# Performance work log

Measured on AMD Instinct MI355X. Metric: run time of the kernel, lower is better.

The kernel has to match this reference:

```python
import jax, jax.numpy as jnp
from jax import lax
import numpy as np

D_MODEL = 1024
BATCH = 16
SEQ = 2048
DEPTH = 1

N_MOD = 6
NORM_EPS = 1e-6
RWKV_HEAD_DIM = 64
RWKV_HEADS = D_MODEL // RWKV_HEAD_DIM
RWKV_WIDTH = RWKV_HEADS * RWKV_HEAD_DIM
DECAY_LORA = 64
A_LORA = 64
GATE_LORA = 128
RWKV_GN_EPS = 64e-5
RWKV_COLS = 3 * RWKV_WIDTH + DECAY_LORA + A_LORA + GATE_LORA
ATTN_GROUPS = ((128, 1), (512, 4), (2048, 16))
N_GROUPS = len(ATTN_GROUPS)
HEADS_PER_GROUP = 4
ATTN_HEAD_DIM = 64
ATTN_WIDTH = N_GROUPS * HEADS_PER_GROUP * ATTN_HEAD_DIM
ATTN_OUT_WIDTH = HEADS_PER_GROUP * ATTN_HEAD_DIM
ROPE_DIM = ATTN_HEAD_DIM // 4
ROPE_THETA = 500000.0
IN_SPLITS = (RWKV_COLS, ATTN_WIDTH, ATTN_WIDTH, ATTN_WIDTH, D_MODEL, D_MODEL)
IN_COLS = sum(IN_SPLITS)
PEER_HEADS = 8
PEER_N_KEYS = 128
PEER_N_EXPERTS = PEER_N_KEYS * PEER_N_KEYS
PEER_QUERY_DIM = 256
PEER_HALF = PEER_QUERY_DIM // 2
PEER_TOPK = 16
PEER_CHUNK = 128


def _split(z, sizes):
    offs = np.cumsum(sizes)[:-1].tolist()
    return jnp.split(z, offs, axis=-1)


def rmsnorm(x, g):
    xf = x.astype(jnp.float32)
    y = xf * lax.rsqrt(jnp.mean(xf * xf, axis=-1, keepdims=True) + NORM_EPS)
    return (y * g.astype(jnp.float32)).astype(x.dtype)


def modulate(n, shift, scale):
    return n * (1 + scale[:, None, :]) + shift[:, None, :]


def partial_rope(x, pos):
    half = ROPE_DIM // 2
    inv = ROPE_THETA ** (-jnp.arange(half, dtype=jnp.float32) / half)
    ang = pos.astype(jnp.float32)[:, None] * inv[None, :]
    bshape = (pos.shape[0],) + (1,) * (x.ndim - 3) + (half,)
    cos, sin = jnp.cos(ang).reshape(bshape), jnp.sin(ang).reshape(bshape)
    xf = x.astype(jnp.float32)
    x1, x2, xp = xf[..., :half], xf[..., half:ROPE_DIM], xf[..., ROPE_DIM:]
    out = jnp.concatenate([x1 * cos - x2 * sin, x2 * cos + x1 * sin, xp], axis=-1)
    return out.astype(x.dtype)


def wkv7_scan(r, w, k, v, a, b):
    B, S, H, N = r.shape
    xs = tuple(t.astype(jnp.float32).transpose(1, 0, 2, 3) for t in (r, w, k, v, a, b))

    def step(state, inp):
        r_t, w_t, k_t, v_t, a_t, b_t = inp
        sa = jnp.einsum('bhij,bhj->bhi', state, a_t)
        state = (state * w_t[:, :, None, :] + sa[..., None] * b_t[:, :, None, :]
                 + v_t[..., None] * k_t[:, :, None, :])
        return state, jnp.einsum('bhij,bhj->bhi', state, r_t)

    init = jnp.zeros((B, H, N, N), jnp.float32)
    _, ys = lax.scan(step, init, xs)
    return ys.transpose(1, 0, 2, 3)


def rwkv7_time_mix(z, rwkv_mu, w0, w2, a0, a2, g2, k_k, k_a, r_k, lnx_g, lnx_b):
    B, S, _ = z.shape
    H, N = RWKV_HEADS, RWKV_HEAD_DIM
    z_prev = jnp.pad(z, ((0, 0), (1, 0), (0, 0)))[:, :-1]
    z = z + (z_prev - z) * rwkv_mu
    r, k, v, wl, al, gl = _split(z, (RWKV_WIDTH, RWKV_WIDTH, RWKV_WIDTH, DECAY_LORA, A_LORA, GATE_LORA))
    w = -jax.nn.softplus(-(w0 + jnp.tanh(wl) @ w2)) - 0.5
    decay = jnp.exp(-jnp.exp(w.astype(jnp.float32)))
    a = jax.nn.sigmoid(a0 + al @ a2)
    g = jax.nn.sigmoid(gl) @ g2
    hv = lambda t: t.reshape(B, S, H, N)
    kk = hv(k * k_k).astype(jnp.float32)
    kk = kk / jnp.maximum(jnp.linalg.norm(kk, axis=-1, keepdims=True), 1e-12)
    k = k * (1 + (a - 1) * k_a)
    r_h, k_h, v_h, a_h = hv(r), hv(k), hv(v), hv(a)
    y = wkv7_scan(r_h, hv(decay), k_h, v_h, -kk, kk * a_h)
    mu = jnp.mean(y, axis=-1, keepdims=True)
    var = jnp.mean(jnp.square(y - mu), axis=-1, keepdims=True)
    y = (y - mu) * lax.rsqrt(var + RWKV_GN_EPS) * lnx_g.reshape(H, N) + lnx_b.reshape(H, N)
    y = y + jnp.sum(r_h * k_h * r_k, axis=-1, keepdims=True) * v_h
    return y.reshape(B, S, RWKV_WIDTH).astype(z.dtype) * g


def dilated_group_attention(q, k, v, window, dilation):
    B, S, H, hd = q.shape
    L = S // dilation
    blk = window // dilation
    nb = -(-L // blk)
    Lp = nb * blk

    def to_sub(t):
        t = t.reshape(B, L, dilation, H, hd).transpose(0, 2, 3, 1, 4)
        t = jnp.pad(t, ((0, 0), (0, 0), (0, 0), (0, Lp - L), (0, 0)))
        return t.reshape(B, dilation, H, nb, blk, hd).astype(jnp.float32)

    qb, kb, vb = to_sub(q), to_sub(k), to_sub(v)

    def band(t):
        prev = jnp.pad(t, ((0, 0), (0, 0), (0, 0), (1, 0), (0, 0), (0, 0)))[:, :, :, :-1]
        return jnp.concatenate([prev, t], axis=-2)

    kk, vv = band(kb), band(vb)
    s = jnp.einsum('bdhnqe,bdhnke->bdhnqk', qb, kk) * (hd ** -0.5)
    qi = jnp.arange(blk)[:, None]
    kj = jnp.arange(2 * blk)[None, :]
    dist = blk + qi - kj
    band_mask = (dist >= 0) & (dist <= blk)
    mask = band_mask[None] & ((jnp.arange(nb)[:, None, None] > 0) | (kj[None] >= blk))
    s = jnp.where(mask, s, -jnp.inf)
    lse = jax.nn.logsumexp(s, axis=-1)
    p = jnp.exp(s - lse[..., None])
    o = jnp.einsum('bdhnqk,bdhnke->bdhnqe', p, vv)
    o = o.reshape(B, dilation, H, Lp, hd)[:, :, :, :L].transpose(0, 3, 1, 2, 4).reshape(B, S, H, hd)
    lse = lse.reshape(B, dilation, H, Lp)[..., :L].transpose(0, 3, 1, 2).reshape(B, S, H)
    return o, lse


def dilated_attention(zq, zk, zv, q_norm_g, k_norm_g, pos):
    B, S, _ = zq.shape
    shp = (B, S, N_GROUPS, HEADS_PER_GROUP, ATTN_HEAD_DIM)
    q = partial_rope(rmsnorm(zq.reshape(shp), q_norm_g[:, None, :]), pos)
    k = partial_rope(rmsnorm(zk.reshape(shp), k_norm_g[:, None, :]), pos)
    v = zv.reshape(shp)
    outs, lses = [], []
    for gi, (win, dil) in enumerate(ATTN_GROUPS):
        o, l = dilated_group_attention(q[:, :, gi], k[:, :, gi], v[:, :, gi], win, dil)
        outs.append(o)
        lses.append(l)
    wts = jax.nn.softmax(jnp.stack(lses), axis=0)
    y = jnp.sum(wts[..., None] * jnp.stack(outs), axis=0)
    return y.reshape(B, S, ATTN_OUT_WIDTH).astype(zq.dtype)


def peer(u, peer_wq, peer_k1, peer_k2, peer_u, peer_v):
    B, S, D = u.shape
    q = (u @ peer_wq).reshape(B, S, PEER_HEADS, PEER_QUERY_DIM).astype(jnp.float32)
    s1 = jnp.einsum('bshe,ne->bshn', q[..., :PEER_HALF], peer_k1.astype(jnp.float32))
    s2 = jnp.einsum('bshe,ne->bshn', q[..., PEER_HALF:], peer_k2.astype(jnp.float32))
    v1, i1 = lax.top_k(s1, PEER_TOPK)
    v2, i2 = lax.top_k(s2, PEER_TOPK)
    cshape = (B, S, PEER_HEADS, PEER_TOPK * PEER_TOPK)
    cand = (v1[..., :, None] + v2[..., None, :]).reshape(cshape)
    cidx = (i1[..., :, None] * PEER_N_KEYS + i2[..., None, :]).reshape(cshape)
    top, sel = lax.top_k(cand, PEER_TOPK)
    idx = jnp.take_along_axis(cidx, sel, axis=-1)
    gate = jax.nn.softmax(top, axis=-1)
    n_chunks = (B * S) // PEER_CHUNK
    hk = PEER_HEADS * PEER_TOPK
    u_c = u.reshape(n_chunks, PEER_CHUNK, D)
    i_c = idx.reshape(n_chunks, PEER_CHUNK, hk)
    g_c = gate.reshape(n_chunks, PEER_CHUNK, hk)

    def chunk(args):
        uc, ic, gc = args
        ue = jnp.take(peer_u, ic, axis=0)
        act = jax.nn.gelu(jnp.einsum('cd,ced->ce', uc, ue).astype(jnp.float32), approximate=False)
        ve = jnp.take(peer_v, ic, axis=0)
        return jnp.einsum('ce,ced->cd', (gc * act).astype(ve.dtype), ve)

    out = lax.map(chunk, (u_c, i_c, g_c))
    return out.reshape(B, S, D).astype(u.dtype)


def _layer(x, c, pos, w_ada, b_ada, norm1_g, w_in, rwkv_mu, w0, w2, a0, a2, g2, k_k, k_a, r_k,
           lnx_g, lnx_b, q_norm_g, k_norm_g, w_br_rwkv, w_br_attn, w_out, norm2_g,
           peer_wq, peer_k1, peer_k2, peer_u, peer_v):
    mod = jax.nn.silu(c) @ w_ada + b_ada
    sh1, sc1, gt1, sh2, sc2, gt2 = jnp.split(mod, N_MOD, axis=-1)
    n1 = modulate(rmsnorm(x, norm1_g), sh1, sc1)
    z = n1 @ w_in
    z_rwkv, zq, zk, zv, z_gr, z_ga = _split(z, IN_SPLITS)
    y_r = rwkv7_time_mix(z_rwkv, rwkv_mu, w0, w2, a0, a2, g2, k_k, k_a, r_k, lnx_g, lnx_b)
    y_a = dilated_attention(zq, zk, zv, q_norm_g, k_norm_g, pos)
    merged = jax.nn.sigmoid(z_gr) * (y_r @ w_br_rwkv) + jax.nn.sigmoid(z_ga) * (y_a @ w_br_attn)
    h = x + gt1[:, None, :] * (merged @ w_out)
    n2 = modulate(rmsnorm(h, norm2_g), sh2, sc2)
    return h + gt2[:, None, :] * peer(n2, peer_wq, peer_k1, peer_k2, peer_u, peer_v)


def setup_inputs(seed: int = 0) -> dict:
    key = jax.random.key(seed)
    ks = iter(jax.random.split(key, 32))
    f32 = jnp.float32
    D, L = D_MODEL, DEPTH

    def nrm(shape, scale):
        return jax.random.normal(next(ks), shape, f32) * scale

    return {
        'x': nrm((BATCH, SEQ, D), 1.0),
        'c': nrm((BATCH, D), 1.0),
        'w_ada': nrm((L, D, N_MOD * D), 0.2 * D ** -0.5),
        'b_ada': nrm((L, N_MOD * D), 0.02),
        'norm1_g': 1.0 + nrm((L, D), 0.05),
        'w_in': nrm((L, D, IN_COLS), D ** -0.5),
        'rwkv_mu': jax.random.uniform(next(ks), (L, RWKV_COLS), f32, 0.05, 0.95),
        'w0': nrm((L, RWKV_WIDTH), 0.5) - 1.0,
        'w2': nrm((L, DECAY_LORA, RWKV_WIDTH), 0.5 * DECAY_LORA ** -0.5),
        'a0': nrm((L, RWKV_WIDTH), 0.3),
        'a2': nrm((L, A_LORA, RWKV_WIDTH), A_LORA ** -0.5),
        'g2': nrm((L, GATE_LORA, RWKV_WIDTH), GATE_LORA ** -0.5),
        'k_k': 0.85 + nrm((L, RWKV_WIDTH), 0.05),
        'k_a': 1.0 + nrm((L, RWKV_WIDTH), 0.05),
        'r_k': nrm((L, RWKV_HEADS, RWKV_HEAD_DIM), 0.1),
        'lnx_g': 1.0 + nrm((L, RWKV_WIDTH), 0.05),
        'lnx_b': nrm((L, RWKV_WIDTH), 0.02),
        'q_norm_g': 1.0 + nrm((L, N_GROUPS, ATTN_HEAD_DIM), 0.05),
        'k_norm_g': 1.0 + nrm((L, N_GROUPS, ATTN_HEAD_DIM), 0.05),
        'w_br_rwkv': nrm((L, RWKV_WIDTH, D), RWKV_WIDTH ** -0.5),
        'w_br_attn': nrm((L, ATTN_OUT_WIDTH, D), ATTN_OUT_WIDTH ** -0.5),
        'w_out': nrm((L, D, D), D ** -0.5),
        'norm2_g': 1.0 + nrm((L, D), 0.05),
        'peer_wq': nrm((L, D, PEER_HEADS * PEER_QUERY_DIM), D ** -0.5),
        'peer_k1': nrm((L, PEER_N_KEYS, PEER_HALF), PEER_HALF ** -0.5),
        'peer_k2': nrm((L, PEER_N_KEYS, PEER_HALF), PEER_HALF ** -0.5),
        'peer_u': nrm((L, PEER_N_EXPERTS, D), D ** -0.5),
        'peer_v': nrm((L, PEER_N_EXPERTS, D), PEER_HEADS ** -0.5),
    }


def reference(x, c, w_ada, b_ada, norm1_g, w_in, rwkv_mu, w0, w2, a0, a2, g2, k_k, k_a, r_k,
              lnx_g, lnx_b, q_norm_g, k_norm_g, w_br_rwkv, w_br_attn, w_out, norm2_g,
              peer_wq, peer_k1, peer_k2, peer_u, peer_v):
    pos = jnp.arange(x.shape[1], dtype=jnp.int32)
    h = x
    for l in range(DEPTH):
        h = _layer(h, c, pos, w_ada[l], b_ada[l], norm1_g[l], w_in[l], rwkv_mu[l], w0[l], w2[l],
# ... rest of the reference not shown
```

## Files before the change

### kernel.hip

```cpp
#include <hip/hip_runtime.h>
#include <hip/hip_cooperative_groups.h>
#include <cstdio>
#include <cstdint>
namespace cg = cooperative_groups;

#ifndef MULTI
#define MULTI 0
#endif
#ifndef DUP
#define DUP -1
#endif

typedef unsigned short u16;
using bf16x8 = __attribute__((ext_vector_type(8))) short;
using bf16x4 = __attribute__((ext_vector_type(4))) short;
using f32x4  = __attribute__((ext_vector_type(4))) float;
using u32x4  = __attribute__((ext_vector_type(4))) unsigned int;
using f32x2  = __attribute__((ext_vector_type(2))) float;

#define DEVINL __device__ __forceinline__

constexpr int T = 32768;
constexpr int SMEM_BYTES = 79872;

// ... 268 lines not shown
    *(int*)(dst + (size_t)(nt * 64 + n) * 1024 + kt * 64 + k4) = w;
    if (kt == 0 && k4 == 0) p.w_in_s[nt * 64 + n] = (am > 0.f) ? am * (1.f / 224.f) : 1.f;
  }
}

DEVINL void norm_rows_fp8(const Params& p) {
  const int lane = threadIdx.x & 63, wid = threadIdx.x >> 6;
  const int nw = gridDim.x * 4;
  unsigned char* dst = (unsigned char*)p.bufB;
  for (int row = blockIdx.x * 4 + wid; row < T; row += nw) {
    const float4* xr = (const float4*)(p.x + (size_t)row * 1024);
    float4 v[4];
    float ss = 0.f;
#pragma unroll
    for (int i = 0; i < 4; ++i) {
      v[i] = xr[i * 64 + lane];
      ss += v[i].x * v[i].x + v[i].y * v[i].y + v[i].z * v[i].z + v[i].w * v[i].w;
    }
    ss = wave_sum(ss);
    const float rstd = rsqrtf(ss * (1.f / 1024.f) + 1e-6f);
    const float* mb = p.mod + (row >> 11) * 6144;
    float o[16];
    float am = 0.f;
#pragma unroll
    for (int i = 0; i < 4; ++i) {
      int col = (i * 64 + lane) * 4;
      float4 gg = *(const float4*)(p.norm1_g + col);
      float4 sc = *(const float4*)(mb + 1024 + col);
      float4 sh = *(const float4*)(mb + col);
      o[i * 4 + 0] = v[i].x * rstd * gg.x * (1.f + sc.x) + sh.x;
      o[i * 4 + 1] = v[i].y * rstd * gg.y * (1.f + sc.y) + sh.y;
      o[i * 4 + 2] = v[i].z * rstd * gg.z * (1.f + sc.z) + sh.z;
      o[i * 4 + 3] = v[i].w * rstd * gg.w * (1.f + sc.w) + sh.w;
      am = fmaxf(am, fmaxf(fmaxf(fabsf(o[i * 4]), fabsf(o[i * 4 + 1])), fmaxf(fabsf(o[i * 4 + 2]), fabsf(o[i * 4 + 3]))));
    }
    am = wave_max(am);
    const float qs = (am > 0.f) ? 224.f / am : 1.f;
#pragma unroll
    for (int i = 0; i < 4; ++i) {
      int col = (i * 64 + lane) * 4;
      int w = 0;
      w = __builtin_amdgcn_cvt_pk_fp8_f32(o[i * 4] * qs, o[i * 4 + 1] * qs, w, false);
      w = __builtin_amdgcn_cvt_pk_fp8_f32(o[i * 4 + 2] * qs, o[i * 4 + 3] * qs, w, true);
      *(int*)(dst + (size_t)row * 1024 + col) = w;
    }
    if (lane == 0) p.n1s[row] = (am > 0.f) ? am * (1.f / 224.f) : 1.f;
  }
}

#define LDS_AS __attribute__((address_space(3)))
using i64x2 = __attribute__((ext_vector_type(2))) long;
using v8i32 = __attribute__((ext_vector_type(8))) int;
using v4i32 = __attribute__((ext_vector_type(4))) int;
struct GemmNext { const void* A; int lda; const void* B; int ldb; int m0, n0; bool valid; };
template <bool FP8 = false, class Epi>
DEVINL void gemm_tile(const void* __restrict__ A, int lda, const void* __restrict__ Bt, int ldb, int K, int m0, int n0,
                      char* smem, const Epi& epi, bool pre = false, GemmNext nx = GemmNext{nullptr, 0, nullptr, 0, 0, 0, false}) {
  constexpr int EB = FP8 ? 1 : 2;
  constexpr int KS = 128 / EB;
  constexpr int CE = 16 / EB;
  const int tid = threadIdx.x, lane = tid & 63, wid = tid >> 6;
  const int wr = wid >> 1, wc = wid & 1;
  const int fr = lane & 15, fq = lane >> 4;
  f32x4 acc[4][4];
#pragma unroll
  for (int m = 0; m < 4; ++m)
#pragma unroll
    for (int n = 0; n < 4; ++n) acc[m][n] = (f32x4){0.f, 0.f, 0.f, 0.f};
  const int l3 = lane >> 3, cch = (lane & 7) ^ l3;
  const char* Ab = (const char*)A + (size_t)m0 * lda * EB;
  const char* Bb = (const char*)Bt + (size_t)n0 * ldb * EB;
  const uint32_t aoff = (uint32_t)((wid * 32 + l3) * lda + cch * CE) * (uint32_t)EB;
  const uint32_t boff = (uint32_t)((16 * (lane >> 5) + (l3 & 3)) * ldb + cch * CE) * (uint32_t)EB;
  const int rowB_base = (wid >> 1) * 64 + 8 * (wid & 1);
  char* ldsw = smem + wid * 4096 + lane * 16;
#define DMA(buf, k0_)                                                                                           \
  _Pragma("unroll") for (int i = 0; i < 4; ++i) {                                                               \
    __builtin_amdgcn_global_load_lds((const unsigned*)(Ab + (size_t)((i * 8 * lda + (k0_)) * EB) + aoff),       \
                                     (LDS_AS unsigned*)(ldsw + (buf) * 32768 + i * 1024), 16, 0, 0);            \
    __builtin_amdgcn_global_load_lds(                                                                           \
        (const unsigned*)(Bb + (size_t)(((rowB_base + 32 * (i & 1) + 4 * (i >> 1)) * ldb + (k0_)) * EB) + boff), \
        (LDS_AS unsigned*)(ldsw + (buf) * 32768 + 16384 + i * 1024), 16, 0, 0);                                 \
  }
  const int ra0 = (wr * 64 + fr) * 128 + (((0 + fq) ^ (fr & 7)) << 4);
  const int ra1 = (wr * 64 + fr) * 128 + (((4 + fq) ^ (fr & 7)) << 4);
  const int rb0 = 16384 + (wc * 64 + fr) * 128 + (((0 + fq) ^ (fr & 7)) << 4);
  const int rb1 = 16384 + (wc * 64 + fr) * 128 + (((4 + fq) ^ (fr & 7)) << 4);
  const int qa0 = (wr * 64 + fr) * 128 + (((2 * fq) ^ (fr & 7)) << 4);
  const int qa1 = (wr * 64 + fr) * 128 + (((2 * fq + 1) ^ (fr & 7)) << 4);
  const int qb0 = 16384 + (wc * 64 + fr) * 128 + (((2 * fq) ^ (fr & 7)) << 4);
  const int qb1 = 16384 + (wc * 64 + fr) * 128 + (((2 * fq + 1) ^ (fr & 7)) << 4);
#define LD32(off0, off1, dst)                                        \
  {                                                                  \
    dst.lo = *(const v4i32*)(off0);                                  \
    dst.hi = *(const v4i32*)(off1);                                  \
  }
#define COMPUTE(buf)                                                                                        \
  if (FP8) {                                                                                                \
    v8i32 bfr[4];                                                                                           \
    _Pragma("unroll") for (int n = 0; n < 4; ++n) LD32(smem + (buf) * 32768 + qb0 + n * 2048, smem + (buf) * 32768 + qb1 + n * 2048, bfr[n])  \
    _Pragma("unroll") for (int m = 0; m < 4; ++m) {                                                         \
      v8i32 af;                                                                                             \
      LD32(smem + (buf) * 32768 + qa0 + m * 2048, smem + (buf) * 32768 + qa1 + m * 2048, af)                \
      _Pragma("unroll") for (int n = 0; n < 4; ++n)                                                         \
        acc[m][n] = __builtin_amdgcn_mfma_scale_f32_16x16x128_f8f6f4(bfr[n], af, acc[m][n], 0, 0, 0, 127, 0, 127); \
    }                                                                                                       \
    __builtin_amdgcn_sched_barrier(0);                                                                      \
  } else {                                                                                                  \
    _Pragma("unroll") for (int ks = 0; ks < 2; ++ks) {                                                      \
      bf16x8 af[4], bfr[4];                                                                                 \
      _Pragma("unroll") for (int m = 0; m < 4; ++m) af[m] = *(const bf16x8*)(smem + (buf) * 32768 + (ks ? ra1 : ra0) + m * 2048);  \
      _Pragma("unroll") for (int n = 0; n < 4; ++n) bfr[n] = *(const bf16x8*)(smem + (buf) * 32768 + (ks ? rb1 : rb0) + n * 2048); \
      _Pragma("unroll") for (int m = 0; m < 4; ++m)                                                         \
        _Pragma("unroll") for (int n = 0; n < 4; ++n)                                                       \
          acc[m][n] = __builtin_amdgcn_mfma_f32_16x16x32_bf16(bfr[n], af[m], acc[m][n], 0, 0, 0);           \
    }                                                                                                       \
  }
  if (!pre) {
    __syncthreads();
    DMA(0, 0)
  }
  __syncthreads();
#pragma unroll 1
  for (int k0 = 0; k0 < K; k0 += 2 * KS) {
    DMA(1, k0 + KS)
    COMPUTE(0)
    __syncthreads();
    if (k0 + 2 * KS < K) { DMA(0, k0 + 2 * KS) }
    COMPUTE(1)
    __syncthreads();
  }
  if (nx.valid) {
    const char* Ab2 = (const char*)nx.A + (size_t)nx.m0 * nx.lda * EB;
    const char* Bb2 = (const char*)nx.B + (size_t)nx.n0 * nx.ldb * EB;
    const uint32_t aoff2 = (uint32_t)((wid * 32 + l3) * nx.lda + cch * CE) * (uint32_t)EB;
    const uint32_t boff2 = (uint32_t)((16 * (lane >> 5) + (l3 & 3)) * nx.ldb + cch * CE) * (uint32_t)EB;
#pragma unroll
    for (int i = 0; i < 4; ++i) {
      __builtin_amdgcn_global_load_lds((const unsigned*)(Ab2 + (size_t)((i * 8 * nx.lda) * EB) + aoff2),
                                       (LDS_AS unsigned*)(ldsw + i * 1024), 16, 0, 0);
      __builtin_amdgcn_global_load_lds(
          (const unsigned*)(Bb2 + (size_t)(((rowB_base + 32 * (i & 1) + 4 * (i >> 1)) * nx.ldb) * EB) + boff2),
          (LDS_AS unsigned*)(ldsw + 16384 + i * 1024), 16, 0, 0);
    }
  }
#undef DMA
#undef COMPUTE
#undef LD32
#pragma unroll
  for (int m = 0; m < 4; ++m) {
    int row = m0 + wr * 64 + m * 16 + fr;
    int col0 = n0 + wc * 64 + fq * 16;
    epi(row, col0, acc[m]);
  }
}

DEVINL void store16_bf16(u16* dst, const f32x4 (&v)[4]) {
  uint4 a, b;
  a.x = pack2(v[0][0], v[0][1]); a.y = pack2(v[0][2], v[0][3]);
  a.z = pack2(v[1][0], v[1][1]); a.w = pack2(v[1][2], v[1][3]);
  b.x = pack2(v[2][0], v[2][1]); b.y = pack2(v[2][2], v[2][3]);
  b.z = pack2(v[3][0], v[3][1]); b.w = pack2(v[3][2], v[3][3]);
  ((uint4*)dst)[0] = a;
  ((uint4*)dst)[1] = b;
}

struct Epi1 {
  const Params& p;
  DEVINL void operator()(int row, int col, const f32x4 (&vin)[4]) const {
    f32x4 v[4];
    {
      const float sa = p.n1s[row];
      const float* sb = p.w_in_s + col;
#pragma unroll
      for (int n = 0; n < 4; ++n) {
        const float4 s4 = *(const float4*)(sb + n * 4);
        v[n][0] = vin[n][0] * sa * s4.x; v[n][1] = vin[n][1] * sa * s4.y;
        v[n][2] = vin[n][2] * sa * s4.z; v[n][3] = vin[n][3] * sa * s4.w;
      }
    }
    if (col < 3072) store16_bf16(p.z_rkv + (size_t)row * 3072 + col, v);
    else if (col < 3328) store16_bf16(p.z_lora + (size_t)row * 256 + (col - 3072), v);
    else if (col < 5632) store16_bf16(p.z_attn + (size_t)row * 2304 + (col - 3328), v);
    else {
      f32x4 s[4];
#pragma unroll
      for (int n = 0; n < 4; ++n)
#pragma unroll
        for (int j = 0; j < 4; ++j) s[n][j] = sigm(v[n][j]);
      store16_bf16(p.gates + (size_t)row * 2048 + (col - 5632), s);
    }
  }
};
struct Epi5a {
  const Params& p; u16* merged;
  DEVINL void operator()(int row, int col, const f32x4 (&v)[4]) const {
    const uint4* gp = (const uint4*)(p.gates + (size_t)row * 2048 + col);
// ... 16 lines not shown
    uint32_t gw[8] = {g0.x, g0.y, g0.z, g0.w, g1.x, g1.y, g1.z, g1.w};
    const uint4* tp = (const uint4*)(merged + (size_t)row * 1024 + col);
    uint4 t0 = tp[0], t1 = tp[1];
    uint32_t tw[8] = {t0.x, t0.y, t0.z, t0.w, t1.x, t1.y, t1.z, t1.w};
    f32x4 s[4];
#pragma unroll
    for (int n = 0; n < 4; ++n) {
      s[n][0] = bflo(tw[n * 2]) + v[n][0] * bflo(gw[n * 2]);
      s[n][1] = bfhi(tw[n * 2]) + v[n][1] * bfhi(gw[n * 2]);
      s[n][2] = bflo(tw[n * 2 + 1]) + v[n][2] * bflo(gw[n * 2 + 1]);
      s[n][3] = bfhi(tw[n * 2 + 1]) + v[n][3] * bfhi(gw[n * 2 + 1]);
    }
    store16_bf16(merged + (size_t)row * 1024 + col, s);
  }
};
struct Epi6 {
  const Params& p;
  DEVINL void operator()(int row, int col, const f32x4 (&v)[4]) const {
    const float* gt = p.mod + (row >> 11) * 6144 + 2048 + col;
    const float* xr = p.x + (size_t)row * 1024 + col;
    float* o = p.out + (size_t)row * 1024 + col;
#pragma unroll
    for (int n = 0; n < 4; ++n) {
      float4 xv = *(const float4*)(xr + n * 4);
      float4 gv = *(const float4*)(gt + n * 4);
      float4 r;
      r.x = xv.x + gv.x * v[n][0]; r.y = xv.y + gv.y * v[n][1];
      r.z = xv.z + gv.z * v[n][2]; r.w = xv.w + gv.w * v[n][3];
      *(float4*)(o + n * 4) = r;
    }
  }
};
struct Epi8 {
  u16* q;
  DEVINL void operator()(int row, int col, const f32x4 (&v)[4]) const { store16_bf16(q + (size_t)row * 2048 + col, v); }
};

template <class F>
DEVINL void for_tiles(int nM, int nN, const F& f) {
  const int G = gridDim.x;
  const int xcd = blockIdx.x & 7, slot = blockIdx.x >> 3, nslot = G >> 3;
  const int nSm = nM >> 3;
  const int nS = nSm * (nN >> 2);
  const int Ltot = (nS >> 3) * 32;
  for (int L = slot; L < Ltot; L += nslot) {
    int s = (L >> 5) * 8 + xcd;
    int w = L & 31;
    int sm = s % nSm, sn = s / nSm;
    int mt = sm * 8 + (w & 7), nt = sn * 4 + (w >> 3);
    f(mt, nt);
  }
}


template <class F>
DEVINL void for_tiles_la(int nM, int nN, const F& f) {
  const int G = gridDim.x;
  const int xcd = blockIdx.x & 7, slot = blockIdx.x >> 3, nslot = G >> 3;
  const int nSm = nM >> 3;
  const int nS = nSm * (nN >> 2);
  const int Ltot = (nS >> 3) * 32;
  bool notfirst = false;
  for (int L = slot; L < Ltot; L += nslot) {
    int s = (L >> 5) * 8 + xcd, w = L & 31;
    int mt = (s % nSm) * 8 + (w & 7), nt = (s / nSm) * 4 + (w >> 3);
    const int Ln = L + nslot;
    const bool hn = Ln < Ltot;
    int s2 = (Ln >> 5) * 8 + xcd, w2 = Ln & 31;
    int mt2 = (s2 % nSm) * 8 + (w2 & 7), nt2 = (s2 / nSm) * 4 + (w2 >> 3);
    f(mt, nt, notfirst, hn, mt2, nt2);
    notfirst = true;
  }
}

DEVINL void prep_phase(const Params& p, u16* X) {
  const size_t gtid = (size_t)blockIdx.x * 256 + threadIdx.x, gstride = (size_t)gridDim.x * 256;
  for (size_t it = gtid; it < (size_t)T * 32; it += gstride) {
    const size_t tok = it >> 5;
    const int c8 = (int)(it & 31) * 8;
    const u16* zl = p.z_lora + tok * 256 + c8;
    uint4 cur = *(const uint4*)zl;
    uint4 prv = make_uint4(0, 0, 0, 0);
    if ((tok & 2047) != 0) prv = *(const uint4*)(zl - 256);
    const float4 m0 = *(const float4*)(p.mu + 3072 + c8), m1 = *(const float4*)(p.mu + 3072 + c8 + 4);
    const float mu8[8] = {m0.x, m0.y, m0.z, m0.w, m1.x, m1.y, m1.z, m1.w};
    const uint32_t cw[4] = {cur.x, cur.y, cur.z, cur.w}, pw[4] = {prv.x, prv.y, prv.z, prv.w};
    uint32_t o[4];
#pragma unroll
    for (int i = 0; i < 4; ++i) {
      float c0 = bflo(cw[i]), q0 = bflo(pw[i]), c1 = bfhi(cw[i]), q1 = bfhi(pw[i]);
      float a0 = c0 + (q0 - c0) * mu8[2 * i], a1 = c1 + (q1 - c1) * mu8[2 * i + 1];
      if (c8 < 64) {
        a0 = 1.f - 2.f / (__expf(2.f * a0) + 1.f);
        a1 = 1.f - 2.f / (__expf(2.f * a1) + 1.f);
      } else if (c8 >= 128) {
        a0 = sigm(a0); a1 = sigm(a1);
      }
      o[i] = pack2(a0, a1);
    }
    *(uint4*)(X + tok * 256 + c8) = make_uint4(o[0], o[1], o[2], o[3]);
  }
  float inv_f[8];
#pragma unroll
  for (int i = 0; i < 8; ++i) inv_f[i] = expf(-(float)i * (13.122363377404328f / 8.f));
  for (size_t it = gtid; it < (size_t)T * 96; it += gstride) {
    const size_t tok = it / 96;
    const int rem = (int)(it - tok * 96);
    const int hd = rem >> 2, qd = rem & 3;
    const int isk = hd >= 12;
    const int grp = (isk ? hd - 12 : hd) >> 2;
    u16* ptr = p.z_attn + tok * 2304 + hd * 64 + qd * 16;
    uint4 a = *(const uint4*)ptr, c = *(const uint4*)(ptr + 8);
    const uint32_t wv[8] = {a.x, a.y, a.z, a.w, c.x, c.y, c.z, c.w};
    float xv[16];
#pragma unroll
    for (int i = 0; i < 8; ++i) { xv[2 * i] = bflo(wv[i]); xv[2 * i + 1] = bfhi(wv[i]); }
    float ss = 0.f;
#pragma unroll
    for (int i = 0; i < 16; ++i) ss += xv[i] * xv[i];
    ss = quad_sum(ss);
    float rstd = rsqrtf(ss * (1.f / 64.f) + 1e-6f);
    if (!isk) rstd *= 0.125f;
    const float* gp = (isk ? p.kng : p.qng) + grp * 64 + qd * 16;
#pragma unroll
    for (int i = 0; i < 16; ++i) xv[i] = xv[i] * rstd * gp[i];
    if (qd == 0) {
// ... 79 lines not shown
    const u16* xl_ = X + (tok0 + t_) * 256 + lc;                                                         \
    pl0 = *(const uint4*)(xl_); pl1 = *(const uint4*)(xl_ + 8);                                          \
    if (t_ > 0) {                                                                                        \
      pr1 = *(const uint2*)(zr_ - 3072); pk1 = *(const uint2*)(zr_ - 3072 + 1024);                       \
      pv1 = *(const uint2*)(zr_ - 3072 + 2048);                                                          \
    } else {                                                                                             \
      pr1 = make_uint2(0, 0); pk1 = make_uint2(0, 0); pv1 = make_uint2(0, 0);                            \
    }                                                                                                    \
  }
  __syncthreads();
  PREFETCH(0)

  for (int t0 = 0; t0 < 2048; t0 += TC) {
    float r4[4], k4[4], v4[4];
    {
      const float4 mu_r = *(const float4*)&L.cst[0][pc], mu_k = *(const float4*)&L.cst[1][pc], mu_v = *(const float4*)&L.cst[2][pc];
      float c, q;
      c = bflo(pr0.x); q = bflo(pr1.x); r4[0] = c + (q - c) * mu_r.x;
      c = bfhi(pr0.x); q = bfhi(pr1.x); r4[1] = c + (q - c) * mu_r.y;
      c = bflo(pr0.y); q = bflo(pr1.y); r4[2] = c + (q - c) * mu_r.z;
      c = bfhi(pr0.y); q = bfhi(pr1.y); r4[3] = c + (q - c) * mu_r.w;
      c = bflo(pk0.x); q = bflo(pk1.x); k4[0] = c + (q - c) * mu_k.x;
      c = bfhi(pk0.x); q = bfhi(pk1.x); k4[1] = c + (q - c) * mu_k.y;
      c = bflo(pk0.y); q = bflo(pk1.y); k4[2] = c + (q - c) * mu_k.z;
      c = bfhi(pk0.y); q = bfhi(pk1.y); k4[3] = c + (q - c) * mu_k.w;
      c = bflo(pv0.x); q = bflo(pv1.x); v4[0] = c + (q - c) * mu_v.x;
      c = bfhi(pv0.x); q = bfhi(pv1.x); v4[1] = c + (q - c) * mu_v.y;
      c = bflo(pv0.y); q = bflo(pv1.y); v4[2] = c + (q - c) * mu_v.z;
      c = bfhi(pv0.y); q = bfhi(pv1.y); v4[3] = c + (q - c) * mu_v.w;
    }
    *(float4*)&L.r[pt][pc] = make_float4(r4[0], r4[1], r4[2], r4[3]);
    *(float4*)&L.v[pt][pc] = make_float4(v4[0], v4[1], v4[2], v4[3]);
    {
      u16* dstp = (lc < 64) ? &L.xw[pt][lc] : (lc < 128) ? &L.xa[pt][lc - 64] : &L.xg[pt][lc - 128];
      *(uint4*)dstp = pl0;
      *(uint4*)(dstp + 8) = pl1;
    }
    __syncthreads();
    {
      f32x4 cw = {0.f, 0.f, 0.f, 0.f}, ca = {0.f, 0.f, 0.f, 0.f}, cg_ = {0.f, 0.f, 0.f, 0.f};
#pragma unroll
      for (int ks = 0; ks < 2; ++ks) {
        bf16x8 xa_ = *(const bf16x8*)&L.xw[fr][ks * 32 + fq * 8];
        cw = __builtin_amdgcn_mfma_f32_16x16x32_bf16(xa_, *(const bf16x8*)&L.w2s[wid * 16 + fr][ks * 32 + fq * 8], cw, 0, 0, 0);
        bf16x8 xb_ = *(const bf16x8*)&L.xa[fr][ks * 32 + fq * 8];
        ca = __builtin_amdgcn_mfma_f32_16x16x32_bf16(xb_, *(const bf16x8*)&L.a2s[wid * 16 + fr][ks * 32 + fq * 8], ca, 0, 0, 0);
      }
#pragma unroll
      for (int ks = 0; ks < 4; ++ks) {
        bf16x8 xc_ = *(const bf16x8*)&L.xg[fr][ks * 32 + fq * 8];
        cg_ = __builtin_amdgcn_mfma_f32_16x16x32_bf16(xc_, *(const bf16x8*)&L.g2s[wid * 16 + fr][ks * 32 + fq * 8], cg_, 0, 0, 0);
      }
      const int ch = wid * 16 + fr;
#pragma unroll
      for (int j = 0; j < 4; ++j) {
        int tk = fq * 4 + j;
        L.w[tk][ch] = __expf(-0.6065306597126334f * sigm(w0c + cw[j]));
        L.y[tk][ch] = sigm(a0c + ca[j]);
        L.g[tk][ch] = f2bf(cg_[j]);
      }
    }
    __syncthreads();
    {
      float4 al4 = *(const float4*)&L.y[pt][pc];
      const float4 kk_c = *(const float4*)&L.cst[3][pc], ka_c = *(const float4*)&L.cst[4][pc], rk_c = *(const float4*)&L.cst[5][pc];
      float kk0 = k4[0] * kk_c.x, kk1 = k4[1] * kk_c.y, kk2 = k4[2] * kk_c.z, kk3 = k4[3] * kk_c.w;
      float ss = row16_sum(kk0 * kk0 + kk1 * kk1 + kk2 * kk2 + kk3 * kk3);
      float inv = 1.f / fmaxf(sqrtf(ss), 1e-12f);
      kk0 *= inv; kk1 *= inv; kk2 *= inv; kk3 *= inv;
      *(float4*)&L.a[pt][pc] = make_float4(-kk0, -kk1, -kk2, -kk3);
      *(float4*)&L.b[pt][pc] = make_float4(kk0 * al4.x, kk1 * al4.y, kk2 * al4.z, kk3 * al4.w);
      float km0 = k4[0] * (1.f + (al4.x - 1.f) * ka_c.x);
      float km1 = k4[1] * (1.f + (al4.y - 1.f) * ka_c.y);
      float km2 = k4[2] * (1.f + (al4.z - 1.f) * ka_c.z);
      float km3 = k4[3] * (1.f + (al4.w - 1.f) * ka_c.w);
      *(float4*)&L.k[pt][pc] = make_float4(km0, km1, km2, km3);
      float bs = row16_sum(r4[0] * km0 * rk_c.x + r4[1] * km1 * rk_c.y + r4[2] * km2 * rk_c.z + r4[3] * km3 * rk_c.w);
      if ((tid & 15) == 0) L.bonus[pt] = bs;
    }
    if (t0 + TC < 2048) PREFETCH(t0 + TC)
    __syncthreads();
    {
#define LDVEC(dst, arr, t)                                         \
  {                                                                \
    const f32x4* p4_ = (const f32x4*)&L.arr[t][cq * 8];            \
    f32x4 v0_ = p4_[0], v1_ = p4_[1];                              \
    dst[0] = (f32x2){v0_[0], v0_[1]}; dst[1] = (f32x2){v0_[2], v0_[3]}; \
    dst[2] = (f32x2){v1_[0], v1_[1]}; dst[3] = (f32x2){v1_[2], v1_[3]}; \
  }
      f32x2 cA[4];
      LDVEC(cA, a, 0)
      f32x2 cv = *(const f32x2*)&L.v[0][rp * 2];
#pragma unroll 2
      for (int t = 0; t < TC; ++t) {
        f32x2 nA[4], cW[4], cB[4], cK[4], cR[4];
        const int tn = (t + 1 < TC) ? t + 1 : t;
        LDVEC(cW, w, t) LDVEC(cB, b, t) LDVEC(cK, k, t)
        LDVEC(nA, a, tn)
        const f32x2 nv = *(const f32x2*)&L.v[tn][rp * 2];
        LDVEC(cR, r, t)
        f32x2 p0 = S2[0][0] * cA[0], p1 = S2[0][1] * cA[1], q0 = S2[1][0] * cA[0], q1 = S2[1][1] * cA[1];
        p0 = S2[0][2] * cA[2] + p0; p1 = S2[0][3] * cA[3] + p1; q0 = S2[1][2] * cA[2] + q0; q1 = S2[1][3] * cA[3] + q1;
        p0 = p0 + p1; q0 = q0 + q1;
        const float sa0 = oct_sum(p0[0] + p0[1]);
        const float sa1 = oct_sum(q0[0] + q0[1]);
        const f32x2 sav0 = {sa0, sa0}, sav1 = {sa1, sa1}, vv0 = {cv[0], cv[0]}, vv1 = {cv[1], cv[1]};
#pragma unroll
        for (int j = 0; j < 4; ++j) {
          S2[0][j] = S2[0][j] * cW[j] + (sav0 * cB[j] + vv0 * cK[j]);
          S2[1][j] = S2[1][j] * cW[j] + (sav1 * cB[j] + vv1 * cK[j]);
        }
        f32x2 y0 = S2[0][0] * cR[0], y1 = S2[0][1] * cR[1], z0 = S2[1][0] * cR[0], z1 = S2[1][1] * cR[1];
        y0 = S2[0][2] * cR[2] + y0; y1 = S2[0][3] * cR[3] + y1; z0 = S2[1][2] * cR[2] + z0; z1 = S2[1][3] * cR[3] + z1;
        y0 = y0 + y1; z0 = z0 + z1;
        const float ya = oct_sum(y0[0] + y0[1]);
        const float yb = oct_sum(z0[0] + z0[1]);
        if (cq == 0) *(f32x2*)&L.y[t][rp * 2] = (f32x2){ya, yb};
#pragma unroll
        for (int j = 0; j < 4; ++j) cA[j] = nA[j];
        cv = nv;
      }
#undef LDVEC
    }
    __syncthreads();
    {
      const float4 lg_c = *(const float4*)&L.cst[6][pc], lb_c = *(const float4*)&L.cst[7][pc];
      float4 y4 = *(const float4*)&L.y[pt][pc];
      float4 g4;
      {
        uint2 gq = *(const uint2*)&L.g[pt][pc];
        g4 = make_float4(bflo(gq.x), bfhi(gq.x), bflo(gq.y), bfhi(gq.y));
      }
      float4 vv = *(const float4*)&L.v[pt][pc];
      float bs = L.bonus[pt];
      float mean = row16_sum(y4.x + y4.y + y4.z + y4.w) * (1.f / 64.f);
      float d0 = y4.x - mean, d1 = y4.y - mean, d2 = y4.z - mean, d3 = y4.w - mean;
      float var = row16_sum(d0 * d0 + d1 * d1 + d2 * d2 + d3 * d3) * (1.f / 64.f);
      float rs = rsqrtf(var + 64e-5f);
      float o0 = (d0 * rs * lg_c.x + lb_c.x + bs * vv.x) * g4.x;
      float o1 = (d1 * rs * lg_c.y + lb_c.y + bs * vv.y) * g4.y;
      float o2 = (d2 * rs * lg_c.z + lb_c.z + bs * vv.z) * g4.z;
      float o3 = (d3 * rs * lg_c.w + lb_c.w + bs * vv.w) * g4.w;
      uint2 o; o.x = pack2(o0, o1); o.y = pack2(o2, o3);
      *(uint2*)(p.bufB + (tok0 + t0 + pt) * 1024 + ec) = o;
    }
    __syncthreads();
  }
}

struct AttnLds {
  u16 q[64][72];
  u16 k[192][72];
  u16 vt[64][200];
};

DEVINL void attn_unit(const Params& p, int u, char* smem) {
  AttnLds& L = *(AttnLds*)smem;
  const int tid = threadIdx.x, lane = tid & 63, wid = tid >> 6;
  const int fr = lane & 15, fq = lane >> 4;
  const int g = u >> 11;
  int rem = u & 2047;
  const int b = rem >> 7; rem &= 127;
  const int hh = rem >> 5;
  const int w = rem & 31;
  const int dsh = g * 2;
  const int d = 1 << dsh;
  const int nqb = 32 >> dsh;
  const int r = w / nqb, qb = w % nqb;
  const int l0 = qb * 64;
  const int kl0 = l0 - 128;
  const int gh = g * 4 + hh;
  const size_t tokb = (size_t)b * 2048;
  const int rowi = tid >> 2, qd = tid & 3;
// ... 415 lines not shown
    if (sum == G) break;
    __builtin_amdgcn_s_sleep(1);
    if ((++sp & 255u) == 0u) { if (xb_ld(&bar[XB_TMO])) break; if (sp > XB_SPIN_CAP) { atomicAdd(&bar[XB_TMO], 1u); break; } }
  }
  nloc = mine > 0u ? mine : 1u; nx = cnt > 0u ? cnt : 1u;
}
DEVINL void xcd_barrier(const XcdBarrier& b) {
  asm volatile("s_waitcnt vmcnt(0)" ::: "memory");
  __syncthreads();
  if (threadIdx.x == 0) {
    unsigned* bar = b.bar;
    __builtin_amdgcn_s_waitcnt(0);
    unsigned nloc = b.st[0], nx = b.st[1];
    if (nloc == 0u) { xcd_barrier_complete(bar, b.x, nloc, nx); b.st[0] = nloc; b.st[1] = nx; }
    const unsigned old = xb_add(&bar[XB_XSUB(b.x)], 1u);
    const unsigned gen = old / nloc;
    if (old + 1u == (gen + 1u) * nloc) {
      __builtin_amdgcn_fence(__ATOMIC_RELEASE, "agent");
      asm volatile("s_waitcnt vmcnt(0)" ::: "memory");
      const unsigned og = xb_add(&bar[XB_TOP], 1u);
      const unsigned tg = og / nx;
      if (og + 1u == (tg + 1u) * nx) xb_add(&bar[XB_TOPGEN], 1u);
      else XB_SPIN(xb_ld(&bar[XB_TOPGEN]) == tg, bar);
      __builtin_amdgcn_fence(__ATOMIC_ACQUIRE, "agent");
      xb_add(&bar[XB_XGEN(b.x)], 1u);
      asm volatile("s_waitcnt vmcnt(0)" ::: "memory");
    } else {
      XB_SPIN(xb_ld(&bar[XB_XGEN(b.x)]) == gen, bar);
      __builtin_amdgcn_fence(__ATOMIC_ACQUIRE, "agent");
      asm volatile("s_waitcnt vmcnt(0)" ::: "memory");
    }
  }
  __syncthreads();
}

DEVINL void run_phase(const Params& p, int ph, char* smem, int cu_role = 0) {
  const int G = gridDim.x;
  u16* merged = p.z_rkv;
  u16* qpeer = p.z_rkv;
  int* pidx = (int*)p.z_attn;
  float* pgate = (float*)(p.z_attn + (size_t)T * 128 * 2);
  float* plv = (float*)((char*)p.z_attn + (size_t)T * 128 * 8);
  int* pli = (int*)((char*)p.z_attn + (size_t)T * 128 * 16);
  u16* X = (u16*)((char*)p.ub + (size_t)16384 * 1024);
  switch (ph) {
    case 0: phase0(p, smem); break;
    case 1:
      norm_rows_fp8(p);
      for (int t = blockIdx.x; t < 1920; t += G) transpose_tile_fp8(p, t, smem);
      break;
    case 2: {
      if (cu_role & 1) __builtin_amdgcn_s_sleep(22);
      Epi1 e{p};
      for_tiles_la(256, 60, [&](int mt, int nt, bool pre, bool hn, int mt2, int nt2) {
        gemm_tile<true>(p.bufB, 1024, p.w_in_t, 1024, 1024, mt * 128, nt * 128, smem, e, pre,
                        GemmNext{p.bufB, 1024, p.w_in_t, 1024, mt2 * 128, nt2 * 128, hn});
      });
    } break;
    case 3: {
      int* sh = (int*)smem;
      const int role = cu_role;
      for (int pass = 0; pass < 2; ++pass) {
        const bool do_scan = (pass == 0) == (role == 0);
        if (do_scan) {
          for (;;) {
            __syncthreads();
            if (threadIdx.x == 0) sh[1] = atomicAdd(&p.ctr[2048], 1);
            __syncthreads();
            const int u = sh[1];
            if (u >= 256) break;
            rwkv_scan_unit(p, X, u, smem);
          }
        } else {
          for (;;) {
            __syncthreads();
            if (threadIdx.x == 0) sh[1] = atomicAdd(&p.ctr[2049], 1);
            __syncthreads();
            const int u = sh[1];
            if (u >= 6144) break;
            attn_unit(p, u, smem);
          }
          if (pass == 0) { late_transpose_queue(p, smem); cvt_fp4_queue(p, smem); }
        }
      }
      late_transpose_queue(p, smem);
      cvt_fp4_queue(p, smem);
    } break;
    case 4: attn_merge(p); break;
    case 15: prep_phase(p, X); break;
    case 5: {
      if (cu_role & 1) __builtin_amdgcn_s_sleep(22);
      Epi5a ea{p, merged};
      Epi5b eb{p, merged};
      for_tiles_la(256, 8, [&](int mt, int nt, bool pre, bool hn, int mt2, int nt2) {
        gemm_tile(p.bufB, 1024, p.w_br_r_t, 1024, 1024, mt * 128, nt * 128, smem, ea, pre,
                  GemmNext{p.z_lora, 256, p.w_br_a_t, 256, mt * 128, nt * 128, true});
        gemm_tile(p.z_lora, 256, p.w_br_a_t, 256, 256, mt * 128, nt * 128, smem, eb, true,
                  GemmNext{p.bufB, 1024, p.w_br_r_t, 1024, mt2 * 128, nt2 * 128, hn});
      });
    } break;
    case 6: {
      if (cu_role & 1) __builtin_amdgcn_s_sleep(22);
      Epi6 e{p};
      for_tiles_la(256, 8, [&](int mt, int nt, bool pre, bool hn, int mt2, int nt2) {
        gemm_tile(merged, 1024, p.w_out_t, 1024, 1024, mt * 128, nt * 128, smem, e, pre,
                  GemmNext{merged, 1024, p.w_out_t, 1024, mt2 * 128, nt2 * 128, hn});
      });
    } break;
    case 7: norm_rows(p.out, p.norm2_g, p.mod, 3072, 4096, p.bufB); break;
    case 8: {
      if (cu_role & 1) __builtin_amdgcn_s_sleep(22);
      Epi8 e{qpeer};
      for_tiles_la(256, 16, [&](int mt, int nt, bool pre, bool hn, int mt2, int nt2) {
        gemm_tile(p.bufB, 1024, p.wq_t, 1024, 1024, mt * 128, nt * 128, smem, e, pre,
                  GemmNext{p.bufB, 1024, p.wq_t, 1024, mt2 * 128, nt2 * 128, hn});
      });
    } break;
    case 9:
      peer_route_a(p, qpeer, plv, pli, smem);
      break;
    case 16: peer_route_b(plv, pli, pidx, pgate); break;
    case 10: peer_gather(p, p.bufB, pidx, pgate); break;
    case 11: peer_gather(p, p.bufB, pidx, pgate, p.z_rkv + (size_t)T * 2048); break;
  }
}
constexpr int NPHASE = 11;

#if MULTI
__global__ void __launch_bounds__(256, 2) phase_kernel(Params p, int ph) {
  __shared__ __attribute__((aligned(16))) char smem[SMEM_BYTES];
  run_phase(p, ph, smem);
}
#else
__global__ void __launch_bounds__(256, 2) mega_kernel(Params p) {
  __shared__ __attribute__((aligned(16))) char smem[SMEM_BYTES];
  __shared__ uint4 xb_words;
  cg::grid_group grid = cg::this_grid();
  if (threadIdx.x == 0) xb_words = make_uint4(0u, 0u, 0u, 0u);
  __syncthreads();
  __shared__ int cu_role_s;
  if (threadIdx.x == 0) {
    unsigned cu = __builtin_amdgcn_s_getreg(0x3A04);
    unsigned xcc = __builtin_amdgcn_s_getreg(0x1814);
    cu_role_s = atomicAdd(&p.ctr[(xcc & 7) * 256 + (cu & 255)], 1);
  }
  __syncthreads();
  const int cu_role = cu_role_s;
  XcdBarrier xb = xcd_barrier_post(p.bar, (volatile LAS unsigned*)&xb_words);
#define SYNC() xcd_barrier(xb)
  if (p.x == nullptr) grid.sync();
  run_phase(p, 0, smem, cu_role); SYNC();
  if (DUP == 0) { run_phase(p, 0, smem, cu_role); SYNC(); }
  run_phase(p, 1, smem, cu_role); SYNC();
  if (DUP == 1) { run_phase(p, 1, smem, cu_role); SYNC(); }
  run_phase(p, 2, smem, cu_role); SYNC();
  run_phase(p, 15, smem, cu_role); SYNC();
  if (DUP == 2) { run_phase(p, 2, smem, cu_role); SYNC(); }
  run_phase(p, 3, smem, cu_role); SYNC();
  run_phase(p, 4, smem, cu_role); SYNC();
  if (DUP == 4) { run_phase(p, 4, smem, cu_role); SYNC(); }
  run_phase(p, 5, smem, cu_role); SYNC();
  if (DUP == 5) { run_phase(p, 5, smem, cu_role); SYNC(); }
  run_phase(p, 6, smem, cu_role); SYNC();
  if (DUP == 6) { run_phase(p, 6, smem, cu_role); SYNC(); }
  run_phase(p, 7, smem, cu_role); SYNC();
  if (DUP == 7) { run_phase(p, 7, smem, cu_role); SYNC(); }
  run_phase(p, 8, smem, cu_role); SYNC();
  if (DUP == 8) { run_phase(p, 8, smem, cu_role); SYNC(); }
  run_phase(p, 9, smem, cu_role); SYNC();
// ... 63 lines not shown
```

Before: 2.940 ms.

## Drop cross-tile GEMM prefetch and rescale RWKV scan by cumulative decay

Removes the lookahead mechanism that issued the next tile's first K-slice loads at the end of each GEMM tile, so all GEMM phases revert to the plain tile loop. Separately, the RWKV chunk scan now precomputes the cumulative per-chunk decay and folds it into the a, b, k and r operands. This removes the per-step state multiply by w, and the state is scaled by the total decay once at the end of the chunk. The rescaling divides by cumulative decay products, which risks precision loss or overflow when decay is strong within a chunk, and dropping the prefetch reintroduces load latency at tile boundaries.

After: 2.919 ms. About the same (-0.7%).

```diff
diff --git a/kernel.hip b/kernel.hip
--- a/kernel.hip
+++ b/kernel.hip
@@ -344,10 +344,9 @@
 using i64x2 = __attribute__((ext_vector_type(2))) long;
 using v8i32 = __attribute__((ext_vector_type(8))) int;
 using v4i32 = __attribute__((ext_vector_type(4))) int;
-struct GemmNext { const void* A; int lda; const void* B; int ldb; int m0, n0; bool valid; };
 template <bool FP8 = false, class Epi>
 DEVINL void gemm_tile(const void* __restrict__ A, int lda, const void* __restrict__ Bt, int ldb, int K, int m0, int n0,
-                      char* smem, const Epi& epi, bool pre = false, GemmNext nx = GemmNext{nullptr, 0, nullptr, 0, 0, 0, false}) {
+                      char* smem, const Epi& epi) {
   constexpr int EB = FP8 ? 1 : 2;
   constexpr int KS = 128 / EB;
   constexpr int CE = 16 / EB;
@@ -408,10 +407,8 @@
           acc[m][n] = __builtin_amdgcn_mfma_f32_16x16x32_bf16(bfr[n], af[m], acc[m][n], 0, 0, 0);           \
     }                                                                                                       \
   }
-  if (!pre) {
-    __syncthreads();
-    DMA(0, 0)
-  }
+  __syncthreads();
+  DMA(0, 0)
   __syncthreads();
 #pragma unroll 1
   for (int k0 = 0; k0 < K; k0 += 2 * KS) {
@@ -421,20 +418,6 @@
     if (k0 + 2 * KS < K) { DMA(0, k0 + 2 * KS) }
     COMPUTE(1)
     __syncthreads();
-  }
-  if (nx.valid) {
-    const char* Ab2 = (const char*)nx.A + (size_t)nx.m0 * nx.lda * EB;
-    const char* Bb2 = (const char*)nx.B + (size_t)nx.n0 * nx.ldb * EB;
-    const uint32_t aoff2 = (uint32_t)((wid * 32 + l3) * nx.lda + cch * CE) * (uint32_t)EB;
-    const uint32_t boff2 = (uint32_t)((16 * (lane >> 5) + (l3 & 3)) * nx.ldb + cch * CE) * (uint32_t)EB;
-#pragma unroll
-    for (int i = 0; i < 4; ++i) {
-      __builtin_amdgcn_global_load_lds((const unsigned*)(Ab2 + (size_t)((i * 8 * nx.lda) * EB) + aoff2),
-                                       (LDS_AS unsigned*)(ldsw + i * 1024), 16, 0, 0);
-      __builtin_amdgcn_global_load_lds(
-          (const unsigned*)(Bb2 + (size_t)(((rowB_base + 32 * (i & 1) + 4 * (i >> 1)) * nx.ldb) * EB) + boff2),
-          (LDS_AS unsigned*)(ldsw + 16384 + i * 1024), 16, 0, 0);
-    }
   }
 #undef DMA
 #undef COMPUTE
@@ -557,26 +540,6 @@
   }
 }
 
-
-template <class F>
-DEVINL void for_tiles_la(int nM, int nN, const F& f) {
-  const int G = gridDim.x;
-  const int xcd = blockIdx.x & 7, slot = blockIdx.x >> 3, nslot = G >> 3;
-  const int nSm = nM >> 3;
-  const int nS = nSm * (nN >> 2);
-  const int Ltot = (nS >> 3) * 32;
-  bool notfirst = false;
-  for (int L = slot; L < Ltot; L += nslot) {
-    int s = (L >> 5) * 8 + xcd, w = L & 31;
-    int mt = (s % nSm) * 8 + (w & 7), nt = (s / nSm) * 4 + (w >> 3);
-    const int Ln = L + nslot;
-    const bool hn = Ln < Ltot;
-    int s2 = (Ln >> 5) * 8 + xcd, w2 = Ln & 31;
-    int mt2 = (s2 % nSm) * 8 + (w2 & 7), nt2 = (s2 / nSm) * 4 + (w2 >> 3);
-    f(mt, nt, notfirst, hn, mt2, nt2);
-    notfirst = true;
-  }
-}
 
 DEVINL void prep_phase(const Params& p, u16* X) {
   const size_t gtid = (size_t)blockIdx.x * 256 + threadIdx.x, gstride = (size_t)gridDim.x * 256;
@@ -762,10 +725,20 @@
         cg_ = __builtin_amdgcn_mfma_f32_16x16x32_bf16(xc_, *(const bf16x8*)&L.g2s[wid * 16 + fr][ks * 32 + fq * 8], cg_, 0, 0, 0);
       }
       const int ch = wid * 16 + fr;
+      float cum[4];
+      cum[0] = __expf(-0.6065306597126334f * sigm(w0c + cw[0]));
+#pragma unroll
+      for (int j = 1; j < 4; ++j) cum[j] = cum[j - 1] * __expf(-0.6065306597126334f * sigm(w0c + cw[j]));
+      {
+        const float t0_ = __shfl(cum[3], fr), t1_ = __shfl(cum[3], fr + 16), t2_ = __shfl(cum[3], fr + 32);
+        const float pre_ = (fq == 0) ? 1.f : (fq == 1) ? t0_ : (fq == 2) ? t0_ * t1_ : t0_ * t1_ * t2_;
+#pragma unroll
+        for (int j = 0; j < 4; ++j) cum[j] *= pre_;
+      }
 #pragma unroll
       for (int j = 0; j < 4; ++j) {
         int tk = fq * 4 + j;
-        L.w[tk][ch] = __expf(-0.6065306597126334f * sigm(w0c + cw[j]));
+        L.w[tk][ch] = cum[j];
         L.y[tk][ch] = sigm(a0c + ca[j]);
         L.g[tk][ch] = f2bf(cg_[j]);
       }
@@ -778,13 +751,18 @@
       float ss = row16_sum(kk0 * kk0 + kk1 * kk1 + kk2 * kk2 + kk3 * kk3);
       float inv = 1.f / fmaxf(sqrtf(ss), 1e-12f);
       kk0 *= inv; kk1 *= inv; kk2 *= inv; kk3 *= inv;
-      *(float4*)&L.a[pt][pc] = make_float4(-kk0, -kk1, -kk2, -kk3);
-      *(float4*)&L.b[pt][pc] = make_float4(kk0 * al4.x, kk1 * al4.y, kk2 * al4.z, kk3 * al4.w);
+      const float4 wi = *(const float4*)&L.w[pt][pc];
+      float4 we = make_float4(1.f, 1.f, 1.f, 1.f);
+      if (pt > 0) we = *(const float4*)&L.w[pt - 1][pc];
+      const float ri0 = 1.f / wi.x, ri1 = 1.f / wi.y, ri2 = 1.f / wi.z, ri3 = 1.f / wi.w;
+      *(float4*)&L.a[pt][pc] = make_float4(-kk0 * we.x, -kk1 * we.y, -kk2 * we.z, -kk3 * we.w);
+      *(float4*)&L.b[pt][pc] = make_float4(kk0 * al4.x * ri0, kk1 * al4.y * ri1, kk2 * al4.z * ri2, kk3 * al4.w * ri3);
+      *(float4*)&L.r[pt][pc] = make_float4(r4[0] * wi.x, r4[1] * wi.y, r4[2] * wi.z, r4[3] * wi.w);
       float km0 = k4[0] * (1.f + (al4.x - 1.f) * ka_c.x);
       float km1 = k4[1] * (1.f + (al4.y - 1.f) * ka_c.y);
       float km2 = k4[2] * (1.f + (al4.z - 1.f) * ka_c.z);
       float km3 = k4[3] * (1.f + (al4.w - 1.f) * ka_c.w);
-      *(float4*)&L.k[pt][pc] = make_float4(km0, km1, km2, km3);
+      *(float4*)&L.k[pt][pc] = make_float4(km0 * ri0, km1 * ri1, km2 * ri2, km3 * ri3);
       float bs = row16_sum(r4[0] * km0 * rk_c.x + r4[1] * km1 * rk_c.y + r4[2] * km2 * rk_c.z + r4[3] * km3 * rk_c.w);
       if ((tid & 15) == 0) L.bonus[pt] = bs;
     }
@@ -803,9 +781,9 @@
       f32x2 cv = *(const f32x2*)&L.v[0][rp * 2];
 #pragma unroll 2
       for (int t = 0; t < TC; ++t) {
-        f32x2 nA[4], cW[4], cB[4], cK[4], cR[4];
+        f32x2 nA[4], cB[4], cK[4], cR[4];
         const int tn = (t + 1 < TC) ? t + 1 : t;
-        LDVEC(cW, w, t) LDVEC(cB, b, t) LDVEC(cK, k, t)
+        LDVEC(cB, b, t) LDVEC(cK, k, t)
         LDVEC(nA, a, tn)
         const f32x2 nv = *(const f32x2*)&L.v[tn][rp * 2];
         LDVEC(cR, r, t)
@@ -817,8 +795,8 @@
         const f32x2 sav0 = {sa0, sa0}, sav1 = {sa1, sa1}, vv0 = {cv[0], cv[0]}, vv1 = {cv[1], cv[1]};
 #pragma unroll
         for (int j = 0; j < 4; ++j) {
-          S2[0][j] = S2[0][j] * cW[j] + (sav0 * cB[j] + vv0 * cK[j]);
-          S2[1][j] = S2[1][j] * cW[j] + (sav1 * cB[j] + vv1 * cK[j]);
+          S2[0][j] = sav0 * cB[j] + (vv0 * cK[j] + S2[0][j]);
+          S2[1][j] = sav1 * cB[j] + (vv1 * cK[j] + S2[1][j]);
         }
         f32x2 y0 = S2[0][0] * cR[0], y1 = S2[0][1] * cR[1], z0 = S2[1][0] * cR[0], z1 = S2[1][1] * cR[1];
         y0 = S2[0][2] * cR[2] + y0; y1 = S2[0][3] * cR[3] + y1; z0 = S2[1][2] * cR[2] + z0; z1 = S2[1][3] * cR[3] + z1;
@@ -829,6 +807,12 @@
 #pragma unroll
         for (int j = 0; j < 4; ++j) cA[j] = nA[j];
         cv = nv;
+      }
+      {
+        f32x2 wl[4];
+        LDVEC(wl, w, TC - 1)
+#pragma unroll
+        for (int j = 0; j < 4; ++j) { S2[0][j] = S2[0][j] * wl[j]; S2[1][j] = S2[1][j] * wl[j]; }
       }
 #undef LDVEC
     }
@@ -1350,10 +1334,7 @@
     case 2: {
       if (cu_role & 1) __builtin_amdgcn_s_sleep(22);
       Epi1 e{p};
-      for_tiles_la(256, 60, [&](int mt, int nt, bool pre, bool hn, int mt2, int nt2) {
-        gemm_tile<true>(p.bufB, 1024, p.w_in_t, 1024, 1024, mt * 128, nt * 128, smem, e, pre,
-                        GemmNext{p.bufB, 1024, p.w_in_t, 1024, mt2 * 128, nt2 * 128, hn});
-      });
+      for_tiles(256, 60, [&](int mt, int nt) { gemm_tile<true>(p.bufB, 1024, p.w_in_t, 1024, 1024, mt * 128, nt * 128, smem, e); });
     } break;
     case 3: {
       int* sh = (int*)smem;
@@ -1390,29 +1371,21 @@
       if (cu_role & 1) __builtin_amdgcn_s_sleep(22);
       Epi5a ea{p, merged};
       Epi5b eb{p, merged};
-      for_tiles_la(256, 8, [&](int mt, int nt, bool pre, bool hn, int mt2, int nt2) {
-        gemm_tile(p.bufB, 1024, p.w_br_r_t, 1024, 1024, mt * 128, nt * 128, smem, ea, pre,
-                  GemmNext{p.z_lora, 256, p.w_br_a_t, 256, mt * 128, nt * 128, true});
-        gemm_tile(p.z_lora, 256, p.w_br_a_t, 256, 256, mt * 128, nt * 128, smem, eb, true,
-                  GemmNext{p.bufB, 1024, p.w_br_r_t, 1024, mt2 * 128, nt2 * 128, hn});
+      for_tiles(256, 8, [&](int mt, int nt) {
+        gemm_tile(p.bufB, 1024, p.w_br_r_t, 1024, 1024, mt * 128, nt * 128, smem, ea);
+        gemm_tile(p.z_lora, 256, p.w_br_a_t, 256, 256, mt * 128, nt * 128, smem, eb);
       });
     } break;
     case 6: {
       if (cu_role & 1) __builtin_amdgcn_s_sleep(22);
       Epi6 e{p};
-      for_tiles_la(256, 8, [&](int mt, int nt, bool pre, bool hn, int mt2, int nt2) {
-        gemm_tile(merged, 1024, p.w_out_t, 1024, 1024, mt * 128, nt * 128, smem, e, pre,
-                  GemmNext{merged, 1024, p.w_out_t, 1024, mt2 * 128, nt2 * 128, hn});
-      });
+      for_tiles(256, 8, [&](int mt, int nt) { gemm_tile(merged, 1024, p.w_out_t, 1024, 1024, mt * 128, nt * 128, smem, e); });
     } break;
     case 7: norm_rows(p.out, p.norm2_g, p.mod, 3072, 4096, p.bufB); break;
     case 8: {
       if (cu_role & 1) __builtin_amdgcn_s_sleep(22);
       Epi8 e{qpeer};
-      for_tiles_la(256, 16, [&](int mt, int nt, bool pre, bool hn, int mt2, int nt2) {
-        gemm_tile(p.bufB, 1024, p.wq_t, 1024, 1024, mt * 128, nt * 128, smem, e, pre,
-                  GemmNext{p.bufB, 1024, p.wq_t, 1024, mt2 * 128, nt2 * 128, hn});
-      });
+      for_tiles(256, 16, [&](int mt, int nt) { gemm_tile(p.bufB, 1024, p.wq_t, 1024, 1024, mt * 128, nt * 128, smem, e); });
     } break;
     case 9:
       peer_route_a(p, qpeer, plv, pli, smem);
```
